# Optimization experiments

Measured on AMD Instinct MI355X. Metric: run time of the kernel, lower is better.

The kernel has to match this reference:

```python
"""Hybrid streaming-encoder trunk.

DEPTH layers, each: RMSNorm -> one combined input projection whose columns are split among four
parallel token mixers (A: chunk-band attention with clipped relative-position bias, B: multi-head latent
attention with decoupled rotary key, C: forgetting attention, D: Conformer convolution module) ->
per-branch projection to D_MODEL -> per-channel sigmoid-gated sum -> output projection -> residual;
then RMSNorm -> squared-ReLU MLP -> residual. A final RMSNorm closes the trunk.

Inputs: x (BATCH, SEQ, D_MODEL) float32, positions (BATCH, SEQ) int32 (absolute stream positions, used
by the rotary key of mixer B), per-layer parameters stacked on a leading DEPTH axis.
Output: (BATCH, SEQ, D_MODEL).
"""
import jax, jax.numpy as jnp
from jax import lax
import numpy as np

D_MODEL = 1024
BATCH = 4
SEQ = 4096
DEPTH = 2

CHUNK = 64
Q_BLOCK = 128
HEAD_DIM = 64
NORM_EPS = 1e-6

A_HEADS = 4
A_W = A_HEADS * HEAD_DIM
A_LEFT_CHUNKS = 8
A_MAX_REL = 128

B_HEADS = 4
B_Q_LORA = 256
B_KV_LORA = 128
B_NOPE = 64
B_ROPE = 32
B_V = 64
ROPE_THETA = 10000.0

C_HEADS = 4
C_W = C_HEADS * HEAD_DIM
FORGET_BIAS_MEAN = 3.0

CONV_CH = 256
CONV_K = 31

N_BRANCH = 4
BRANCH_W = 256
D_FF = 4 * D_MODEL

IN_SPLITS = (A_W, A_W, A_W,
             B_Q_LORA, B_KV_LORA, B_ROPE,
             C_W, C_W, C_W, C_HEADS,
             CONV_CH, CONV_CH)
IN_COLS = sum(IN_SPLITS)


def _normal(key, shape, scale):
    return scale * jax.random.normal(key, shape, jnp.float32)


def rms_norm(x, g):
    xf = x.astype(jnp.float32)
    y = xf * lax.rsqrt(jnp.mean(xf * xf, axis=-1, keepdims=True) + NORM_EPS)
    return (y * g.astype(jnp.float32)).astype(x.dtype)


def layer_norm(x, g, b):
    xf = x.astype(jnp.float32)
    mu = jnp.mean(xf, axis=-1, keepdims=True)
    xc = xf - mu
    var = jnp.mean(xc * xc, axis=-1, keepdims=True)
    y = xc * lax.rsqrt(var + NORM_EPS) * g.astype(jnp.float32) + b.astype(jnp.float32)
    return y.astype(x.dtype)


def apply_rope(x, positions):
    half = x.shape[-1] // 2
    inv_freq = 1.0 / (ROPE_THETA ** (jnp.arange(half, dtype=jnp.float32) / half))
    ang = positions.astype(jnp.float32)[..., None] * inv_freq
    if x.ndim == 4:
        ang = ang[:, :, None, :]
    cos, sin = jnp.cos(ang), jnp.sin(ang)
    xf = x.astype(jnp.float32)
    x1, x2 = xf[..., :half], xf[..., half:]
    return jnp.concatenate([x1 * cos - x2 * sin, x2 * cos + x1 * sin], axis=-1).astype(x.dtype)


def chunk_band_attention(q, k, v, rel_table):
    """Each chunk of CHUNK queries attends to its own chunk and the A_LEFT_CHUNKS previous chunks.
    q, k, v: (B, S, H, D); rel_table: (H, 2*A_MAX_REL+1). Returns (B, S, H, D)."""
    b, s, h, d = q.shape
    nc = s // CHUNK
    w = A_LEFT_CHUNKS + 1
    qc = q.reshape(b, nc, CHUNK, h, d)

    def band(t):
        tc = t.reshape(b, nc, CHUNK, h, t.shape[-1])
        tp = jnp.pad(tc, ((0, 0), (A_LEFT_CHUNKS, 0), (0, 0), (0, 0), (0, 0)))
        return jnp.concatenate([tp[:, j:j + nc] for j in range(w)], axis=2)

    kb, vb = band(k), band(v)
    key_chunk = jnp.arange(nc)[:, None] + jnp.arange(w)[None, :] - A_LEFT_CHUNKS
    valid = jnp.repeat(key_chunk >= 0, CHUNK, axis=1)
    rel = (jnp.arange(CHUNK)[:, None] + A_LEFT_CHUNKS * CHUNK) - jnp.arange(w * CHUNK)[None, :]
    rel_idx = jnp.clip(rel, -A_MAX_REL, A_MAX_REL) + A_MAX_REL
    bias = rel_table[:, rel_idx].astype(jnp.float32)
    scores = jnp.einsum('bcqhd,bckhd->bchqk', qc, kb).astype(jnp.float32) * (d ** -0.5)
    scores = scores + bias[None, None]
    scores = jnp.where(valid[None, :, None, None, :], scores, -jnp.inf)
    p = jax.nn.softmax(scores, axis=-1).astype(v.dtype)
    out = jnp.einsum('bchqk,bckhd->bcqhd', p, vb)
    return out.reshape(b, s, h, -1)


def block_causal_attention(q, k, v, causal_unit, log_forget_cum=None):
    """Dense softmax attention swept in Q_BLOCK query blocks. Key s is visible to query t iff
    s // causal_unit <= t // causal_unit (causal_unit=CHUNK: chunk-causal, 1: per-frame causal).
    If log_forget_cum (B, S, H) is given, logits get F[t] - F[s] = sum_{s<j<=t} log f_j.
    q, k: (B, S, H, Dk); v: (B, S, H, Dv). Returns (B, S, H, Dv)."""
    b, s, h, dk = q.shape
    nb = s // Q_BLOCK
    scale = dk ** -0.5
    key_unit = jnp.arange(s) // causal_unit
    qb = q.reshape(b, nb, Q_BLOCK, h, dk).swapaxes(0, 1)
    starts = jnp.arange(nb) * Q_BLOCK

    def attend(q_blk, start, f_blk):
        sc = jnp.einsum('bqhd,bkhd->bhqk', q_blk, k).astype(jnp.float32) * scale
        if f_blk is not None:
            f_k = log_forget_cum.transpose(0, 2, 1)[:, :, None, :]
            sc = sc + f_blk.transpose(0, 2, 1)[..., None] - f_k
        q_unit = (start + jnp.arange(Q_BLOCK)) // causal_unit
        mask = key_unit[None, :] <= q_unit[:, None]
        sc = jnp.where(mask[None, None], sc, -jnp.inf)
        p = jax.nn.softmax(sc, axis=-1).astype(v.dtype)
        return jnp.einsum('bhqk,bkhd->bqhd', p, v)

    if log_forget_cum is None:
        out = lax.map(lambda xs: attend(xs[0], xs[1], None), (qb, starts))
    else:
        fb = log_forget_cum.reshape(b, nb, Q_BLOCK, h).swapaxes(0, 1)
        out = lax.map(lambda xs: attend(xs[0], xs[1], xs[2]), (qb, starts, fb))
    return out.swapaxes(0, 1).reshape(b, s, h, -1)


def hybrid_layer(x, positions, g_mix, w_in, w_gate, b_gate, rel_bias, g_q_lat, w_uq, g_kv_lat, w_ukv,
                 b_forget, w_dw, b_dw, g_conv_ln, b_conv_ln, w_branch, w_o, g_ffn, w_up, w_down):
    b, s, _ = x.shape
    h = rms_norm(x, g_mix)
    split_points = [int(i) for i in np.cumsum(IN_SPLITS)[:-1]]
    (a_q, a_k, a_v, b_qlat, b_kvlat, b_krope,
     c_q, c_k, c_v, c_f, d_val, d_gate) = jnp.split(h @ w_in, split_points, axis=-1)

    def heads(t, n):
        return t.reshape(b, s, n, -1)

    out_a = chunk_band_attention(heads(a_q, A_HEADS), heads(a_k, A_HEADS), heads(a_v, A_HEADS), rel_bias)

    q = (rms_norm(b_qlat, g_q_lat) @ w_uq).reshape(b, s, B_HEADS, B_NOPE + B_ROPE)
    q = jnp.concatenate([q[..., :B_NOPE], apply_rope(q[..., B_NOPE:], positions)], axis=-1)
    kv = (rms_norm(b_kvlat, g_kv_lat) @ w_ukv).reshape(b, s, B_HEADS, B_NOPE + B_V)
    k_rot = apply_rope(b_krope, positions)
    k = jnp.concatenate([kv[..., :B_NOPE],
                         jnp.broadcast_to(k_rot[:, :, None, :], (b, s, B_HEADS, B_ROPE))], axis=-1)
    out_b = block_causal_attention(q, k, kv[..., B_NOPE:], CHUNK)

    log_f = jax.nn.log_sigmoid(c_f.astype(jnp.float32) + b_forget.astype(jnp.float32))
    f_cum = jnp.cumsum(log_f, axis=1)
    out_c = block_causal_attention(heads(c_q, C_HEADS), heads(c_k, C_HEADS), heads(c_v, C_HEADS), 1, f_cum)

    u = d_val * jax.nn.sigmoid(d_gate)
    u = lax.conv_general_dilated(u, w_dw[:, None, :], window_strides=(1,), padding=[(CONV_K - 1, 0)],
                                 dimension_numbers=('NWC', 'WIO', 'NWC'),
                                 feature_group_count=CONV_CH) + b_dw
    out_d = jax.nn.silu(layer_norm(u, g_conv_ln, b_conv_ln))

    branches = jnp.stack([out_a.reshape(b, s, BRANCH_W), out_b.reshape(b, s, BRANCH_W),
                          out_c.reshape(b, s, BRANCH_W), out_d], axis=2)
    proj = jnp.einsum('bsnc,ncd->bsnd', branches, w_branch)
    gates = jax.nn.sigmoid(h @ w_gate + b_gate).reshape(b, s, N_BRANCH, D_MODEL)
    x = x + jnp.sum(gates * proj, axis=2) @ w_o

    hf = rms_norm(x, g_ffn)
    x = x + jnp.square(jax.nn.relu(hf @ w_up)) @ w_down
    return x


def setup_inputs(seed: int = 0) -> dict:
    key = jax.random.key(seed)
    ks = jax.random.split(key, 24)
    L = DEPTH
    x = _normal(ks[0], (BATCH, SEQ, D_MODEL), 1.0)
    offset = jax.random.randint(ks[1], (BATCH, 1), 0, 4 * SEQ, dtype=jnp.int32)
    positions = offset + jnp.arange(SEQ, dtype=jnp.int32)[None, :]
    return dict(
        x=x,
        positions=positions,
        g_mix=1.0 + _normal(ks[2], (L, D_MODEL), 0.05),
        w_in=_normal(ks[3], (L, D_MODEL, IN_COLS), D_MODEL ** -0.5),
        w_gate=_normal(ks[4], (L, D_MODEL, N_BRANCH * D_MODEL), D_MODEL ** -0.5),
        b_gate=_normal(ks[5], (L, N_BRANCH * D_MODEL), 0.02),
        rel_bias=_normal(ks[6], (L, A_HEADS, 2 * A_MAX_REL + 1), 0.2),
        g_q_lat=1.0 + _normal(ks[7], (L, B_Q_LORA), 0.05),
        w_uq=_normal(ks[8], (L, B_Q_LORA, B_HEADS * (B_NOPE + B_ROPE)), B_Q_LORA ** -0.5),
        g_kv_lat=1.0 + _normal(ks[9], (L, B_KV_LORA), 0.05),
        w_ukv=_normal(ks[10], (L, B_KV_LORA, B_HEADS * (B_NOPE + B_V)), B_KV_LORA ** -0.5),
        b_forget=FORGET_BIAS_MEAN + _normal(ks[11], (L, C_HEADS), 0.5),
        w_dw=_normal(ks[12], (L, CONV_K, CONV_CH), CONV_K ** -0.5),
        b_dw=_normal(ks[13], (L, CONV_CH), 0.02),
        g_conv_ln=1.0 + _normal(ks[14], (L, CONV_CH), 0.05),
        b_conv_ln=_normal(ks[15], (L, CONV_CH), 0.02),
        w_branch=_normal(ks[16], (L, N_BRANCH, BRANCH_W, D_MODEL), BRANCH_W ** -0.5),
        w_o=_normal(ks[17], (L, D_MODEL, D_MODEL), D_MODEL ** -0.5),
        g_ffn=1.0 + _normal(ks[18], (L, D_MODEL), 0.05),
        w_up=_normal(ks[19], (L, D_MODEL, D_FF), D_MODEL ** -0.5),
        w_down=_normal(ks[20], (L, D_FF, D_MODEL), D_FF ** -0.5),
        g_final=1.0 + _normal(ks[21], (D_MODEL,), 0.05),
    )


def reference(x, positions, g_mix, w_in, w_gate, b_gate, rel_bias, g_q_lat, w_uq, g_kv_lat, w_ukv,
              b_forget, w_dw, b_dw, g_conv_ln, b_conv_ln, w_branch, w_o, g_ffn, w_up, w_down, g_final):
    for l in range(DEPTH):
        x = hybrid_layer(x, positions, g_mix[l], w_in[l], w_gate[l], b_gate[l], rel_bias[l],
                         g_q_lat[l], w_uq[l], g_kv_lat[l], w_ukv[l], b_forget[l], w_dw[l], b_dw[l],
                         g_conv_ln[l], b_conv_ln[l], w_branch[l], w_o[l], g_ffn[l], w_up[l], w_down[l])
    return rms_norm(x, g_final)
```

## Files before the change

kernel.hip:

```cpp
#include <hip/hip_runtime.h>
#include <hip/hip_cooperative_groups.h>
#include <cstdio>
#include <cstdint>
namespace cg = cooperative_groups;

#define LAS __attribute__((address_space(3)))
typedef unsigned short bf16_t;
typedef short bf16x8 __attribute__((ext_vector_type(8)));
typedef short s16x4 __attribute__((ext_vector_type(4)));
typedef float f32x4 __attribute__((ext_vector_type(4)));
typedef float f32x16 __attribute__((ext_vector_type(16)));
typedef unsigned u32x4 __attribute__((ext_vector_type(4)));
typedef unsigned u32x2 __attribute__((ext_vector_type(2)));
typedef float f32x2_t __attribute__((ext_vector_type(2)));
typedef __bf16 bf16x2_t __attribute__((ext_vector_type(2)));

constexpr int NB = 4, SEQ = 4096, DM = 1024, TOK = NB * SEQ, DFF = 4096, INC = 2468, PLD = 2560;
constexpr int C_AQ = 0, C_AK = 256, C_AV = 512, C_BQL = 768, C_BKVL = 1024, C_BKR = 1152, C_CQ = 1184, C_CK = 1440, C_CV = 1696, C_CF = 1952, C_DV = 1956, C_DG = 2212;
constexpr float LOG2E = 1.4426950408889634f;
constexpr float EPS = 1e-6f;
constexpr size_t MiB = 1u << 20;
constexpr size_t WS_W1T = 4 * MiB, WS_W2T = 12 * MiB, WS_XN = 20 * MiB, WS_PROJ = 52 * MiB, WS_XA = 52 * MiB, WS_H = 116 * MiB;
constexpr size_t WS_QKVB = 132 * MiB, WS_MIXED = 132 * MiB, WS_BR = 164 * MiB, WS_LAT = 196 * MiB, WS_U = 208 * MiB;
constexpr size_t WS_WINT = 216 * MiB, WS_WGT = 221 * MiB, WS_WLT = 229 * MiB, WS_WBT = 230 * MiB, WS_WOT = 238 * MiB;
constexpr size_t WS_CTL = 244 * MiB, WS_FCUM = 244 * MiB + 256 * 1024, WS_KROT = 245 * MiB, WS_END = 256 * MiB;
constexpr size_t WS_WINT1 = 251 * MiB, WS_WLT1 = 0, WS_LATSS = 1 * MiB;
constexpr size_t WS_ROWSS = 246 * MiB, ROWSS_STRIDE = (size_t)TOK * 16;
constexpr int LDS_RINV = 131072 + 1024 + 16384;
constexpr int LDS_BYTES = LDS_RINV + 1024;

struct Args {
    const float* x; const int* pos; const float* g_mix; const float* w_in; const float* w_gate; const float* b_gate; const float* rel_bias;
    const float* g_q_lat; const float* w_uq; const float* g_kv_lat; const float* w_ukv; const float* b_forget; const float* w_dw; const float* b_dw;
    const float* g_conv_ln; const float* b_conv_ln; const float* w_branch; const float* w_o; const float* g_ffn; const float* w_up; const float* w_down; const float* g_final;
    float* out; unsigned char* ws;
};

typedef const __attribute__((address_space(4))) Args* cargs_t;
__device__ __forceinline__ cargs_t get_args() { cargs_t p = (cargs_t)__builtin_amdgcn_kernarg_segment_ptr(); asm volatile("" : "+s"(p)); return p; }
__device__ __forceinline__ int fresh_tid() { int t = threadIdx.x; asm volatile("" : "+v"(t)); return t; }
__device__ __forceinline__ float bf2f(unsigned short b) { return __uint_as_float((unsigned)b << 16); }
__device__ __forceinline__ unsigned pk2(float lo, float hi) { f32x2_t v = {lo, hi}; bf16x2_t b = __builtin_convertvector(v, bf16x2_t); return __builtin_bit_cast(unsigned, b); }
__device__ __forceinline__ float lo_f(unsigned w) { return __uint_as_float(w << 16); }
__device__ __forceinline__ float hi_f(unsigned w) { return __uint_as_float(w & 0xffff0000u); }
__device__ __forceinline__ float wave_sum(float v) {
#pragma unroll
    for (int o = 1; o < 64; o <<= 1) v += __shfl_xor(v, o);
    return v;
}
__device__ __forceinline__ float sigmoidf_(float x) { return 1.0f / (1.0f + __expf(-x)); }
#define LDS_WAIT() asm volatile("s_waitcnt lgkmcnt(0)" ::: "memory")
__device__ __forceinline__ float row_rinv(const float* slots, int row, int fq) {
    const f32x4 a = *(const f32x4*)(slots + (size_t)row * 16 + 4 * fq);
    float s = (a.x + a.y) + (a.z + a.w);
    s += __shfl_xor(s, 16); s += __shfl_xor(s, 32);
    return __builtin_amdgcn_rsqf(s * (1.0f / 1024.0f) + EPS);
}
__device__ __forceinline__ void fill_rinv_table(LAS unsigned char* lds, const float* slots, int pm) {
    const int t = fresh_tid();
    if (t < 256) { const f32x4* p = (const f32x4*)(slots + (size_t)(pm * 256 + t) * 16); const f32x4 a = p[0], b = p[1], c = p[2], d = p[3];
        const float s = (((a.x + a.y) + (a.z + a.w)) + ((b.x + b.y) + (b.z + b.w))) + (((c.x + c.y) + (c.z + c.w)) + ((d.x + d.y) + (d.z + d.w)));
        ((LAS float*)(lds + LDS_RINV))[t] = __builtin_amdgcn_rsqf(s * (1.0f / 1024.0f) + EPS); }
    __syncthreads();
}
__device__ __forceinline__ float lds_rinv_read(unsigned addr) { float r; asm volatile("ds_read_b32 %0, %1" : "=v"(r) : "v"(addr)); return r; }
namespace pg8 {
constexpr int BM = 256, BK = 64, HALF = 128, HTB = HALF * BK * 2, STAGE_BYTES = 8 * HTB, NXCD = 8, WGM = 8;
__host__ __device__ __forceinline__ int lds_byte(int r, int c) { const int st = (r >> 4) * 2 + (c >> 5), rr = r & 15, cc = c & 31, ob = rr * 64 + cc * 2; return st * 1024 + (ob ^ (((ob >> 9) & 1) << 5)); }
__host__ __device__ __forceinline__ void stage_rc(int b, int& R, int& C) { const int st = b / 1024, sb = b % 1024, swz = sb ^ (((sb >> 9) & 1) << 5); R = (st >> 1) * 16 + swz / 64; C = (st & 1) * 32 + (swz % 64) / 2; }
__host__ __device__ __forceinline__ int perm32(int rho) { const int n = rho >> 4, i = rho & 15; return 8 * (i >> 2) + 4 * n + (i & 3); }

struct Unit { int pm, pn, nt, kind; const char* a; const char* b; };

__device__ __forceinline__ bool tile_of(int L, int nM, int nN, int& pm, int& pn) {
    const int nwg = nM * nN; if (L >= nwg) return false;
    int wgid = L; { const int q = nwg / NXCD, r = nwg % NXCD, xcd = wgid % NXCD, off = wgid / NXCD; wgid = (xcd < r ? xcd * (q + 1) : r * (q + 1) + (xcd - r) * q) + off; }
    const int nig = WGM * nN, gid = wgid / nig, fm = gid * WGM, gsz = (nM - fm) < WGM ? (nM - fm) : WGM;
    pm = fm + ((wgid % nig) % gsz); pn = (wgid % nig) / gsz; return true;
}
struct PlainOrder {
    const char* A; const char* Bt; int lda, ldb, nM, nN, nt, G, c;
    __device__ __forceinline__ bool next(int i, Unit& u) const {
        int pm, pn; if (!tile_of(i * G + c, nM, nN, pm, pn)) return false;
        u.pm = pm; u.pn = pn; u.nt = nt; u.kind = 0; u.a = A + (size_t)pm * 256 * lda * 2; u.b = Bt + (size_t)pn * 256 * ldb * 2; return true;
    }
};
struct GateBranchOrder {
    const char* XN; const char* BR; const char* WgT; const char* WbT; int G, c;
    __device__ __forceinline__ bool next(int i, Unit& u) const {
        const int gi = i >> 3, j = i & 7; int pm, pd; if (!tile_of(gi * G + c, 64, 4, pm, pd)) return false;
        const int n = j >> 1, kind = j & 1; u.pm = pm; u.pn = n * 4 + pd; u.kind = kind;
        if (kind == 0) { u.nt = 16; u.a = XN + (size_t)pm * 256 * 1024 * 2; u.b = WgT + (size_t)u.pn * 256 * 1024 * 2; }
        else { u.nt = 4; u.a = BR + ((size_t)pm * 256 * 1024 + n * 256) * 2; u.b = WbT + ((size_t)u.pn * 256 * 1024 + n * 256) * 2; }
        return true;
    }
};

template <int ACT  , int RS  , bool LATSS = false  > struct EpiBf16 {
    static constexpr bool PERM = true; struct State {};
    bf16_t* O; int ldc; const float* rowss; int pm_tab; unsigned tab; float* latss;
    __device__ __forceinline__ void operator()(const f32x4 (&acc)[2][2][4][2], State&, const Unit& u, int wr, int wc, int fr, int fq) const {
        asm volatile("" : "+v"(fr), "+v"(fq));
        const int row0 = u.pm * BM + wr * 64 + fr, col0 = u.pn * BM + wc * 32 + 8 * fq;
        float rv[2][4];
        if (RS == 1) {
            if (u.pm == pm_tab) {
#pragma unroll
                for (int ai = 0; ai < 2; ++ai)
#pragma unroll
                    for (int m = 0; m < 4; ++m) rv[ai][m] = lds_rinv_read(tab + (unsigned)(wr * 64 + fr + ai * HALF + m * 16) * 4u);
                asm volatile("s_waitcnt lgkmcnt(0)" : "+v"(rv[0][0]), "+v"(rv[0][1]), "+v"(rv[0][2]), "+v"(rv[0][3]), "+v"(rv[1][0]), "+v"(rv[1][1]), "+v"(rv[1][2]), "+v"(rv[1][3]));
            } else {
#pragma unroll
                for (int ai = 0; ai < 2; ++ai)
#pragma unroll
                    for (int m = 0; m < 4; ++m) rv[ai][m] = row_rinv(rowss, row0 + ai * HALF + m * 16, fq);
            }
        }
#pragma unroll
        for (int ai = 0; ai < 2; ++ai)
#pragma unroll
            for (int m = 0; m < 4; ++m) { bf16_t* rowp = O + (size_t)(row0 + ai * HALF + m * 16) * ldc + col0;
                float rinv = 1.f; if (RS == 1) rinv = rv[ai][m];
                if (RS == 2) { const f32x4 a = *(const f32x4*)(latss + (size_t)(row0 + ai * HALF + m * 16) * 8 + (u.pn >= 2 ? 4 : 0));
                    rinv = __builtin_amdgcn_rsqf(((a.x + a.y) + (a.z + a.w)) * (u.pn >= 2 ? (1.0f / 128.0f) : (1.0f / 256.0f)) + EPS); }
                float lss = 0.f;
#pragma unroll
                for (int bj = 0; bj < 2; ++bj) { f32x4 v0 = acc[ai][bj][m][0], v1 = acc[ai][bj][m][1];
                    if (RS) { v0 = v0 * rinv; v1 = v1 * rinv; }
                    if (LATSS) { if (bj == 0 || u.pn == 3) lss += ((v0.x * v0.x + v0.y * v0.y) + (v0.z * v0.z + v0.w * v0.w)) + ((v1.x * v1.x + v1.y * v1.y) + (v1.z * v1.z + v1.w * v1.w)); }
                    if (ACT == 2) {
#pragma unroll
                        for (int e = 0; e < 4; ++e) { const float a0 = fmaxf(v0[e], 0.f), a1 = fmaxf(v1[e], 0.f); v0[e] = a0 * a0; v1[e] = a1 * a1; } }
                    u32x4 w; w.x = pk2(v0[0], v0[1]); w.y = pk2(v0[2], v0[3]); w.z = pk2(v1[0], v1[1]); w.w = pk2(v1[2], v1[3]);
                    *(u32x4*)(rowp + bj * HALF) = w; }
                if (LATSS) { if (u.pn == 3 || u.pn == 4) { lss += __shfl_xor(lss, 16); lss += __shfl_xor(lss, 32);
                    if (fq == 0) latss[(size_t)(row0 + ai * HALF + m * 16) * 8 + (u.pn == 4 ? 4 : 0) + wc] = lss; } } }
    }
};
template <bool BASEF32> struct EpiRes {
    static constexpr bool PERM = true; struct State {};
    const void* base; bf16_t* out; float* rowss;
    __device__ __forceinline__ void operator()(const f32x4 (&acc)[2][2][4][2], State&, const Unit& u, int wr, int wc, int fr, int fq) const {
        asm volatile("" : "+v"(fr), "+v"(fq));
        const int row0 = u.pm * BM + wr * 64 + fr, col0 = u.pn * BM + wc * 32 + 8 * fq;
#pragma unroll
        for (int ai = 0; ai < 2; ++ai) {
            f32x4 bs[4][2][2];
#pragma unroll
            for (int m = 0; m < 4; ++m) { const size_t off = (size_t)(row0 + ai * HALF + m * 16) * 1024 + col0;
#pragma unroll
                for (int bj = 0; bj < 2; ++bj) {
                    if (BASEF32) { bs[m][bj][0] = *(const f32x4*)((const float*)base + off + bj * HALF); bs[m][bj][1] = *(const f32x4*)((const float*)base + off + bj * HALF + 4); }
                    else { const u32x4 w = *(const u32x4*)((const bf16_t*)base + off + bj * HALF);
                        bs[m][bj][0] = (f32x4){lo_f(w.x), hi_f(w.x), lo_f(w.y), hi_f(w.y)}; bs[m][bj][1] = (f32x4){lo_f(w.z), hi_f(w.z), lo_f(w.w), hi_f(w.w)}; } } }
            asm volatile("" ::: "memory");
#pragma unroll
            for (int m = 0; m < 4; ++m) { const int row = row0 + ai * HALF + m * 16; const size_t off = (size_t)row * 1024 + col0; float ss = 0.f;
#pragma unroll
                for (int bj = 0; bj < 2; ++bj) { const f32x4 v0 = bs[m][bj][0] + acc[ai][bj][m][0], v1 = bs[m][bj][1] + acc[ai][bj][m][1];
                    u32x4 w; w.x = pk2(v0[0], v0[1]); w.y = pk2(v0[2], v0[3]); w.z = pk2(v1[0], v1[1]); w.w = pk2(v1[2], v1[3]); *(u32x4*)(out + off + bj * HALF) = w;
                    ss += ((v0.x * v0.x + v0.y * v0.y) + (v0.z * v0.z + v0.w * v0.w)) + ((v1.x * v1.x + v1.y * v1.y) + (v1.z * v1.z + v1.w * v1.w)); }
                ss += __shfl_xor(ss, 16); ss += __shfl_xor(ss, 32); if (fq == 0) rowss[(size_t)row * 16 + u.pn * 4 + wc] = ss; }
            asm volatile("" ::: "memory");
        }
    }
};
struct EpiGateBranch {
    static constexpr bool PERM = true;
    struct State { unsigned g8[2][2][4][2]; };
    bf16_t* mixed; const float* bgate; const float* rowss; LAS unsigned* glds;
    __device__ __forceinline__ void operator()(const f32x4 (&acc)[2][2][4][2], State& st, const Unit& u, int wr, int wc, int fr, int fq) const {
        asm volatile("" : "+v"(fr), "+v"(fq));
        const int rl0 = wr * 64 + fr, cl0 = wc * 32 + 8 * fq, n = u.pn >> 2, pd = u.pn & 3;
        LAS unsigned* gl = glds + (wr * 4 + wc) * 512 + (fq * 16 + fr) * 8;
        if (u.kind == 0) {
            f32x4 bv[2][2];
#pragma unroll
            for (int bj = 0; bj < 2; ++bj)
#pragma unroll
                for (int q = 0; q < 2; ++q) bv[bj][q] = *(const f32x4*)(bgate + u.pn * BM + cl0 + bj * HALF + 4 * q);
#pragma unroll
            for (int ai = 0; ai < 2; ++ai)
#pragma unroll
                for (int m = 0; m < 4; ++m) {
                    const float rinv = row_rinv(rowss, u.pm * BM + rl0 + ai * HALF + m * 16, fq);
#pragma unroll
                    for (int bj = 0; bj < 2; ++bj)
#pragma unroll
                        for (int q = 0; q < 2; ++q) { const f32x4 v = acc[ai][bj][m][q] * rinv + bv[bj][q]; unsigned w = 0u;
#pragma unroll
                            for (int e = 0; e < 4; ++e) w |= (unsigned)(sigmoidf_(v[e]) * 255.0f + 0.5f) << (8 * e);
                            if (ai == 1 && bj == 1) gl[m * 2 + q] = w; else st.g8[ai][bj][m][q] = w; } }
        } else {
#pragma unroll
            for (int ai = 0; ai < 2; ++ai) {
                u32x4 oo[4][2];
#pragma unroll
                for (int m = 0; m < 4; ++m) { const int rl = rl0 + ai * HALF + m * 16; const bf16_t* mp = mixed + (size_t)(u.pm * BM + rl) * 1024 + pd * 256 + cl0;
#pragma unroll
                    for (int bj = 0; bj < 2; ++bj) { oo[m][bj] = (u32x4){0u, 0u, 0u, 0u}; if (n > 0) oo[m][bj] = *(const u32x4*)(mp + bj * HALF); } }
                asm volatile("" ::: "memory");
#pragma unroll
                for (int m = 0; m < 4; ++m) { const int rl = rl0 + ai * HALF + m * 16; bf16_t* mp = mixed + (size_t)(u.pm * BM + rl) * 1024 + pd * 256 + cl0;
#pragma unroll
                    for (int bj = 0; bj < 2; ++bj) { const unsigned g0 = (ai == 1 && bj == 1) ? gl[m * 2] : st.g8[ai][bj][m][0], g1 = (ai == 1 && bj == 1) ? gl[m * 2 + 1] : st.g8[ai][bj][m][1]; const u32x4 o = oo[m][bj]; const f32x4 a0 = acc[ai][bj][m][0] * (1.0f / 255.0f), a1 = acc[ai][bj][m][1] * (1.0f / 255.0f);
                        float v[8];
                        v[0] = fmaf(a0[0], (float)(g0 & 255u), lo_f(o.x)); v[1] = fmaf(a0[1], (float)((g0 >> 8) & 255u), hi_f(o.x)); v[2] = fmaf(a0[2], (float)((g0 >> 16) & 255u), lo_f(o.y)); v[3] = fmaf(a0[3], (float)(g0 >> 24), hi_f(o.y));
                        v[4] = fmaf(a1[0], (float)(g1 & 255u), lo_f(o.z)); v[5] = fmaf(a1[1], (float)((g1 >> 8) & 255u), hi_f(o.z)); v[6] = fmaf(a1[2], (float)((g1 >> 16) & 255u), lo_f(o.w)); v[7] = fmaf(a1[3], (float)(g1 >> 24), hi_f(o.w));
                        u32x4 w; w.x = pk2(v[0], v[1]); w.y = pk2(v[2], v[3]); w.z = pk2(v[4], v[5]); w.w = pk2(v[6], v[7]);
                        *(u32x4*)(mp + bj * HALF) = w; } }
                asm volatile("" ::: "memory");
            }
        }
    }
};

template <class Epi, class Sched>
__device__ __forceinline__ void gemm_phase(LAS unsigned char* lds, const int lda, const int ldb, const Sched& S, const Epi& E) {
    const int tid = fresh_tid(), wid = __builtin_amdgcn_readfirstlane(tid >> 6), lane = tid & 63, wr = wid >> 2, wc = wid & 3, fr = lane & 15, fq = lane >> 4;
    unsigned voffA[2], voffB[2];
#pragma unroll
    for (int i = 0; i < 2; ++i) { int R, C; stage_rc(tid * 16 + i * 8192, R, C); const int Rb = Epi::PERM ? ((R & ~31) + perm32(R & 31)) : R;
        voffA[i] = (unsigned)(R * lda + C) * 2u; voffB[i] = (unsigned)(Rb * ldb + C) * 2u; }
    const size_t kstep = (size_t)(BK * 2);
    const size_t hstepA = (size_t)HALF * lda * 2, hstepB = (size_t)HALF * ldb * 2;
    const unsigned ldsw = (unsigned)wid * 1024u;
    const int aoff = lds_byte(wr * 64 + fr, fq * 8), boff = lds_byte(wc * 32 + fr, fq * 8);
#define PG8_SA(b, h) (((b) * 2 + (h)) * HTB)
#define PG8_SB(b, h) ((4 + (b) * 2 + (h)) * HTB)
#define PG8_STAGE(bufoff, gbase, voff) do { _Pragma("unroll") for (int _i = 0; _i < 2; ++_i) \
        __builtin_amdgcn_global_load_lds((const unsigned*)((const char*)(gbase) + (voff)[_i]), (LAS unsigned*)(lds + (bufoff) + ldsw + _i * 8192), 16, 0, 0); } while (0)
#define PG8_LDA(dst, b, h) do { _Pragma("unroll") for (int m = 0; m < 4; ++m) _Pragma("unroll") for (int k = 0; k < 2; ++k) dst[m][k] = *(const LAS bf16x8*)(lds + PG8_SA(b, h) + aoff + m * 2048 + k * 1024); } while (0)
#define PG8_LDB(dst, b, h) do { _Pragma("unroll") for (int n = 0; n < 2; ++n) _Pragma("unroll") for (int k = 0; k < 2; ++k) dst[n][k] = *(const LAS bf16x8*)(lds + PG8_SB(b, h) + boff + n * 2048 + k * 1024); } while (0)
#define PG8_MMA(ai, bj, At, Bt) do { __builtin_amdgcn_s_setprio(1); _Pragma("unroll") for (int m = 0; m < 4; ++m) _Pragma("unroll") for (int n = 0; n < 2; ++n) _Pragma("unroll") for (int k = 0; k < 2; ++k) \
        acc[ai][bj][m][n] = __builtin_amdgcn_mfma_f32_16x16x32_bf16(Bt[n][k], At[m][k], acc[ai][bj][m][n], 0, 0, 0); __builtin_amdgcn_s_setprio(0); } while (0)
#define PG8_WAIT_V(n) asm volatile("s_waitcnt vmcnt(" #n ")" ::: "memory")
#define PG8_WAIT_L(n) asm volatile("s_waitcnt lgkmcnt(" #n ")" ::: "memory")
#define PG8_BAR __builtin_amdgcn_s_barrier()
#define PG8_SCHED __builtin_amdgcn_sched_barrier(0)
    Unit cur, nxt; int ui = 0;
    if (!S.next(0, cur)) return;
    f32x4 acc[2][2][4][2];
#pragma unroll
    for (int a = 0; a < 2; ++a)
#pragma unroll
        for (int b = 0; b < 2; ++b)
#pragma unroll
            for (int m = 0; m < 4; ++m)
#pragma unroll
                for (int n = 0; n < 2; ++n) acc[a][b][m][n] = (f32x4){0.f, 0.f, 0.f, 0.f};
    bf16x8 At[4][2], B0[2][2], B1[2][2];
    typename Epi::State est;
    const char* cA = cur.a; const char* cB = cur.b;
    PG8_STAGE(PG8_SB(0, 0), cB, voffB); PG8_STAGE(PG8_SB(0, 1), cB + hstepB, voffB); PG8_STAGE(PG8_SA(0, 0), cA, voffA); PG8_STAGE(PG8_SA(0, 1), cA + hstepA, voffA);
    if (wr == 1) PG8_BAR;
    PG8_WAIT_V(2); PG8_BAR;
    PG8_STAGE(PG8_SB(1, 0), cB + kstep, voffB); PG8_STAGE(PG8_SA(1, 0), cA + kstep, voffA); PG8_STAGE(PG8_SB(1, 1), cB + hstepB + kstep, voffB);
    PG8_WAIT_V(6); PG8_BAR;
    for (;;) {
        const bool has_next = S.next(ui + 1, nxt);
        const char* nA = has_next ? nxt.a : cA; const char* nB = has_next ? nxt.b : cB;
        const int nt = cur.nt;
        for (int t = 0; t < nt; t += 2) {
            const bool last = (t == nt - 2);
            const char* a1 = cA + (size_t)(t + 1) * kstep;
            const char* a2 = last ? nA : cA + (size_t)(t + 2) * kstep; const char* b2 = last ? nB : cB + (size_t)(t + 2) * kstep;
            const char* a3 = a2 + kstep; const char* b3 = b2 + kstep;
            PG8_LDB(B0, 0, 0); PG8_LDB(B1, 0, 1); PG8_SCHED; PG8_LDA(At, 0, 0); PG8_STAGE(PG8_SA(1, 1), a1 + hstepA, voffA);
            PG8_WAIT_V(8); PG8_WAIT_L(0); PG8_BAR; PG8_MMA(0, 0, At, B0); PG8_MMA(0, 1, At, B1); PG8_BAR; PG8_SCHED;
            PG8_LDA(At, 0, 1); PG8_STAGE(PG8_SB(0, 0), b2, voffB); PG8_STAGE(PG8_SB(0, 1), b2 + hstepB, voffB); PG8_STAGE(PG8_SA(0, 0), a2, voffA);
            PG8_WAIT_V(8); PG8_WAIT_L(0); PG8_BAR; PG8_MMA(1, 0, At, B0); PG8_MMA(1, 1, At, B1); PG8_BAR; PG8_SCHED;
            PG8_LDB(B0, 1, 0); PG8_LDB(B1, 1, 1); PG8_SCHED; PG8_LDA(At, 1, 0); PG8_STAGE(PG8_SA(0, 1), a2 + hstepA, voffA);
            PG8_WAIT_V(8); PG8_WAIT_L(0); PG8_BAR; PG8_MMA(0, 0, At, B0); PG8_MMA(0, 1, At, B1); PG8_BAR; PG8_SCHED;
            PG8_LDA(At, 1, 1); PG8_STAGE(PG8_SB(1, 0), b3, voffB); PG8_STAGE(PG8_SB(1, 1), b3 + hstepB, voffB); PG8_STAGE(PG8_SA(1, 0), a3, voffA);
            PG8_WAIT_V(8); PG8_WAIT_L(0); PG8_BAR; PG8_MMA(1, 0, At, B0); PG8_MMA(1, 1, At, B1); PG8_BAR; PG8_SCHED;
        }
        if (wr == 0) PG8_BAR;
        E(acc, est, cur, wr, wc, fr, fq);
        if (!has_next) break;
#pragma unroll
        for (int a = 0; a < 2; ++a)
#pragma unroll
            for (int b = 0; b < 2; ++b)
#pragma unroll
                for (int m = 0; m < 4; ++m)
#pragma unroll
                    for (int n = 0; n < 2; ++n) acc[a][b][m][n] = (f32x4){0.f, 0.f, 0.f, 0.f};
        cur = nxt; cA = nA; cB = nB; ++ui;
        if (wr == 1) PG8_BAR;
    }
    PG8_WAIT_V(0);
    PG8_BAR;
#undef PG8_SA
#undef PG8_SB
#undef PG8_STAGE
#undef PG8_LDA
#undef PG8_LDB
#undef PG8_MMA
#undef PG8_WAIT_V
#undef PG8_WAIT_L
#undef PG8_BAR
#undef PG8_SCHED
}
}

namespace att {
constexpr int VP = 144;
typedef short v4i16_t __attribute__((ext_vector_type(4)));
__device__ __forceinline__ int crow(int i, int h) { return (i & 3) + 8 * (i >> 2) + 4 * h; }
__device__ __forceinline__ s16x4 vtr(const LAS unsigned char* p) { return __builtin_bit_cast(s16x4, __builtin_amdgcn_ds_read_tr16_b64_v4i16((LAS v4i16_t*)p)); }
#define MFMA32(a, b, c) __builtin_amdgcn_mfma_f32_32x32x16_bf16((a), (b), (c), 0, 0, 0)

template <int MODE>
__device__ __forceinline__ void unit(int layer, int b, int h, int qb, LAS unsigned char* lds) {
    const cargs_t ap = get_args();
    unsigned char* const ws_ = ap->ws;
    constexpr int DK = MODE == 1 ? 96 : 64, ND = DK / 16, KP = DK * 2 + 16, KBUF = 64 * KP, VBUF = 64 * VP;
// ... 295 lines not shown
#define REP_P3 1
#define REP_P4 1
#define REP_P5 1
#define REP_P6 1
#define REP_P7 1
#define REP_P8 1
#define REP_P9 1
#define REP_P10 1
#define REP_SYNC 0
#define PHASE_BEGIN(R) _Pragma("unroll 1") for (int rep = 0; rep < (R); ++rep) {
#define PHASE_END GRID_BAR(); }
__global__ void __launch_bounds__(512, 2) fwd_megakernel(Args A_unused) {
    extern __shared__ __attribute__((aligned(16))) unsigned char lds_raw[];
    LAS unsigned char* lds = (LAS unsigned char*)lds_raw;
    {
        if (threadIdx.x < 8) ((LAS unsigned*)(lds + LDS_MISC))[threadIdx.x] = 0u;
        __syncthreads();
        const cargs_t ap = get_args();
        if (threadIdx.x == 0) (void)xb_add((unsigned*)(ap->ws + WS_CTL) + CTL_BAR_WORD + XB_XCNT(xb_xcc_id()), 1u);
    }
    cg::this_grid().sync();

#pragma unroll 1
    for (int l = 0; l < 2; ++l) {
        if (l == 0) {
        PHASE_BEGIN(REP_P1)
            const cargs_t ap = get_args(); unsigned char* const ws = ap->ws;
            const int tid = fresh_tid(), lane = tid & 63, wid = __builtin_amdgcn_readfirstlane(tid >> 6), G = gridDim.x, bx = blockIdx.x, gw = bx * 8 + wid, NGW = G * 8;
            LAS float* scr = (LAS float*)(lds + wid * 16384);
            for (int it = gw; it < 1280; it += NGW) win_item(0, it, scr, lane);
            for (int c = bx * 512 + tid; c < 1024 * 48; c += G * 512) wlat_chunk(0, c);
            const float* xin = ap->x; bf16_t* XN = WSP(bf16_t, WS_XN); float* rss = WSP(float, WS_ROWSS);
            for (int m = gw; m < TOK; m += NGW) prenorm_row(xin + (size_t)m * 1024, XN + (size_t)m * 1024, rss + (size_t)m * 16, lane);
        GRID_BAR(); }
        }
        PHASE_BEGIN(REP_P2)
            const cargs_t ap = get_args(); unsigned char* const ws = ap->ws;
            const char* hin = (l == 0) ? WSP(const char, WS_XN) : (const char*)ap->out;
            pg8::PlainOrder S{hin, (l == 0) ? WSP(const char, WS_WINT) : WSP(const char, WS_WINT1), 1024, 1024, 64, 10, 16, (int)gridDim.x, (int)blockIdx.x};
            const float* slots = WSP(const float, WS_ROWSS) + (size_t)(l * 2) * ROWSS_STRIDE;
            pg8::Unit u0; int pm0 = -1; if (S.next(0, u0)) { pm0 = u0.pm; fill_rinv_table(lds, slots, pm0); }
            pg8::EpiBf16<0, 1, true> E{WSP(bf16_t, WS_PROJ), PLD, slots, pm0, (unsigned)(uintptr_t)(lds + LDS_RINV), WSP(float, WS_LATSS)};
            pg8::gemm_phase(lds, 1024, 1024, S, E);
        PHASE_END
        PHASE_BEGIN(REP_P3)
            const cargs_t ap = get_args(); unsigned char* const ws = ap->ws;
            const int tid = fresh_tid(), lane = tid & 63, wid = __builtin_amdgcn_readfirstlane(tid >> 6), G = gridDim.x, bx = blockIdx.x, gw = bx * 8 + wid, NGW = G * 8;
            const bf16_t* PROJ = WSP(const bf16_t, WS_PROJ);
            if (bx < 16) {
                const int b = bx >> 2, h = bx & 3; const float bf = ap->b_forget[l * 4 + h];
                const bf16_t* src = PROJ + ((size_t)b * SEQ + tid * 8) * PLD + C_CF + h;
                float v[8];
#pragma unroll
                for (int i = 0; i < 8; ++i) v[i] = bf2f(src[(size_t)i * PLD]);
#pragma unroll
                for (int i = 0; i < 8; ++i) { v[i] = logsig(v[i] + bf); if (i) v[i] += v[i - 1]; }
                float incl = v[7];
#pragma unroll
                for (int o = 1; o < 64; o <<= 1) { const float u = __shfl_up(incl, o); if (lane >= o) incl += u; }
                LAS float* wtot = (LAS float*)(lds + 131072 + 64);
                if (lane == 63) wtot[wid] = incl;
                __syncthreads();
                float off = incl - v[7];
                for (int w = 0; w < wid; ++w) off += wtot[w];
                float* dst = WSP(float, WS_FCUM) + (size_t)(b * 4 + h) * SEQ + tid * 8;
                f32x4 o0 = {v[0] + off, v[1] + off, v[2] + off, v[3] + off}, o1 = {v[4] + off, v[5] + off, v[6] + off, v[7] + off};
                *(f32x4*)dst = o0; *(f32x4*)(dst + 4) = o1;
            }
            const int* posp = ap->pos;
            bf16_t* KROT = WSP(bf16_t, WS_KROT); bf16_t* U = WSP(bf16_t, WS_U);
            const float invf = exp2f(-(float)(lane & 15) * 0.8304820237218406f);
            for (int t0 = gw * 4; t0 < TOK; t0 += NGW * 4) {
                u32x2 dv4[4], dg4[4]; float x14[4], x24[4], pos4[4];
#pragma unroll
                for (int j = 0; j < 4; ++j) { const bf16_t* row = PROJ + (size_t)(t0 + j) * PLD;
                    dv4[j] = *(const u32x2*)(row + C_DV + 4 * lane); dg4[j] = *(const u32x2*)(row + C_DG + 4 * lane);
                    x14[j] = bf2f(row[C_BKR + (lane & 15)]); x24[j] = bf2f(row[C_BKR + 16 + (lane & 15)]); pos4[j] = (float)posp[t0 + j]; }
#pragma unroll
                for (int j = 0; j < 4; ++j) { const int t = t0 + j;
                    if (lane < 16) {
                        const float ang = pos4[j] * invf, kk = rintf(ang * 0.15915494309189535f);
                        float rem = fmaf(-kk, 6.2831854820251465f, ang); rem = fmaf(kk, 1.7484555e-7f, rem);
                        const float sn = __sinf(rem), cn = __cosf(rem);
                        const unsigned w = pk2(x14[j] * cn - x24[j] * sn, x24[j] * cn + x14[j] * sn);
                        KROT[(size_t)t * 32 + lane] = (bf16_t)(w & 0xffffu); KROT[(size_t)t * 32 + 16 + lane] = (bf16_t)(w >> 16);
                    }
                    {
                        const u32x2 v = dv4[j], gt = dg4[j];
                        u32x2 o; o.x = pk2(lo_f(v.x) * sigmoidf_(lo_f(gt.x)), hi_f(v.x) * sigmoidf_(hi_f(gt.x))); o.y = pk2(lo_f(v.y) * sigmoidf_(lo_f(gt.y)), hi_f(v.y) * sigmoidf_(hi_f(gt.y)));
                        *(u32x2*)(U + (size_t)t * 256 + 4 * lane) = o;
                    }
                }
            }
            { const cargs_t ap2 = get_args(); unsigned char* const ws = ap2->ws;
              pg8::PlainOrder S{WSP(const char, WS_PROJ) + C_BQL * 2, (l == 0) ? WSP(const char, WS_WLT) : WSP(const char, WS_WLT1), PLD, 384, 64, 4, 6, (int)gridDim.x, (int)blockIdx.x};
              pg8::EpiBf16<0, 2> E{WSP(bf16_t, WS_QKVB), 1024, nullptr, -1, 0u, WSP(float, WS_LATSS)};
              pg8::gemm_phase(lds, PLD, 384, S, E); }
        PHASE_END
        PHASE_BEGIN(REP_P5)
            LAS int* wq = (LAS int*)(lds + 131072);
            for (;;) {
                __syncthreads();
                if (threadIdx.x == 0) { const cargs_t ap = get_args(); wq[0] = atomicAdd((int*)(ap->ws + WS_CTL) + 16 * (l * 8 + rep), 1); }
                __syncthreads();
                const int it = wq[0];
                if (it >= 768 + 256 + N_LATE_ITEMS / 16 + (l == 0 ? 80 + 96 : 0)) break;
                if (it >= 768) {
                    const int tidq = fresh_tid(), laneq = tidq & 63, widq = __builtin_amdgcn_readfirstlane(tidq >> 6);
                    if (it < 1024) conv_tokens(l, ((it - 768) * 8 + widq) * 8, laneq);
                    else if (it >= 1024 + N_LATE_ITEMS / 16) {
                        const int e = it - (1024 + N_LATE_ITEMS / 16);
                        if (e < 80) { LAS float* scr = (LAS float*)(lds + widq * 16384); win_item(l + 1, e * 16 + widq * 2, scr, laneq); win_item(l + 1, e * 16 + widq * 2 + 1, scr, laneq); }
                        else wlat_chunk(l + 1, (e - 80) * 512 + tidq);
                    }
                    else { LAS float* scr = (LAS float*)(lds + widq * 16384); const int r0 = (it - 1024) * 16 + widq * 2; late_weight_item(l, r0, scr, laneq); late_weight_item(l, r0 + 1, scr, laneq); }
                    continue;
                }
                int mode, bh, qb;
                if (it >= 384 && it < 640) { const int a = it - 384; mode = 0; bh = a & 15; qb = a >> 4; }
                else { const int k = it < 384 ? it : it - 256; const int lvl = k >> 5, w = k & 31; qb = 15 - lvl; mode = (w < 16) ? 1 : 2; bh = w & 15; }
                if (mode == 0) att::unit<0>(l, bh >> 2, bh & 3, qb, lds);
                else if (mode == 1) att::unit<1>(l, bh >> 2, bh & 3, qb, lds);
                else att::unit<2>(l, bh >> 2, bh & 3, qb, lds);
            }
        PHASE_END
        PHASE_BEGIN(REP_P6)
            const cargs_t ap = get_args(); unsigned char* const ws = ap->ws;
            const char* hin = (l == 0) ? WSP(const char, WS_XN) : (const char*)ap->out;
            pg8::GateBranchOrder S{hin, WSP(const char, WS_BR), WSP(const char, WS_WGT), WSP(const char, WS_WBT), (int)gridDim.x, (int)blockIdx.x};
            pg8::EpiGateBranch E{WSP(bf16_t, WS_MIXED), ap->b_gate + (size_t)l * 4096, WSP(const float, WS_ROWSS) + (size_t)(l * 2) * ROWSS_STRIDE, (LAS unsigned*)(lds + 131072 + 1024)};
            pg8::gemm_phase(lds, 1024, 1024, S, E);
        PHASE_END
        PHASE_BEGIN(REP_P7)
            const cargs_t ap = get_args(); unsigned char* const ws = ap->ws;
            pg8::PlainOrder S{WSP(const char, WS_MIXED), WSP(const char, WS_WOT), 1024, 1024, 64, 4, 16, (int)gridDim.x, (int)blockIdx.x};
            if (l == 0) { pg8::EpiRes<true> E{ap->x, WSP(bf16_t, WS_XA), WSP(float, WS_ROWSS) + (size_t)1 * ROWSS_STRIDE};
                pg8::gemm_phase(lds, 1024, 1024, S, E); }
            else { pg8::EpiRes<false> E{ap->out, WSP(bf16_t, WS_XA), WSP(float, WS_ROWSS) + (size_t)3 * ROWSS_STRIDE};
                pg8::gemm_phase(lds, 1024, 1024, S, E); }
        PHASE_END
        PHASE_BEGIN(REP_P9)
            const cargs_t ap = get_args(); unsigned char* const ws = ap->ws;
            pg8::PlainOrder S{WSP(const char, WS_XA), WSP(const char, WS_W1T), 1024, 1024, 64, 16, 16, (int)gridDim.x, (int)blockIdx.x};
            const float* slots = WSP(const float, WS_ROWSS) + (size_t)(l * 2 + 1) * ROWSS_STRIDE;
            pg8::Unit u0; int pm0 = -1; if (S.next(0, u0)) { pm0 = u0.pm; fill_rinv_table(lds, slots, pm0); }
            pg8::EpiBf16<2, 1> E{WSP(bf16_t, WS_H), 4096, slots, pm0, (unsigned)(uintptr_t)(lds + LDS_RINV), nullptr};
            pg8::gemm_phase(lds, 1024, 1024, S, E);
        PHASE_END
        PHASE_BEGIN(REP_P10)
            const cargs_t ap = get_args(); unsigned char* const ws = ap->ws;
            pg8::PlainOrder S{WSP(const char, WS_H), WSP(const char, WS_W2T), 4096, 4096, 64, 4, 64, (int)gridDim.x, (int)blockIdx.x};
            if (l == 0) { pg8::EpiRes<false> E{WSP(const bf16_t, WS_XA), (bf16_t*)ap->out, WSP(float, WS_ROWSS) + (size_t)2 * ROWSS_STRIDE};
                pg8::gemm_phase(lds, 4096, 4096, S, E); }
            else { pg8::EpiRes<false> E{WSP(const bf16_t, WS_XA), WSP(bf16_t, WS_XN), WSP(float, WS_ROWSS) + (size_t)4 * ROWSS_STRIDE};
                pg8::gemm_phase(lds, 4096, 4096, S, E); }
        PHASE_END
    }
    _Pragma("unroll 1") for (int i = 0; i < REP_SYNC; ++i) GRID_BAR();
    {
        const cargs_t ap = get_args(); unsigned char* const ws = ap->ws;
        const int tid = fresh_tid(), lane = tid & 63, wid = __builtin_amdgcn_readfirstlane(tid >> 6), gw = blockIdx.x * 8 + wid, NGW = gridDim.x * 8;
        float* out = ap->out; const bf16_t* YF = WSP(const bf16_t, WS_XN); const f32x4* gf = (const f32x4*)ap->g_final + lane; const float* rss = WSP(const float, WS_ROWSS) + (size_t)4 * ROWSS_STRIDE;
        for (int m = gw; m < TOK; m += NGW) {
            const float rinv = __builtin_amdgcn_rsqf(wave_sum(lane < 16 ? rss[(size_t)m * 16 + lane] : 0.f) * (1.0f / 1024.0f) + EPS);
            const u32x2* yr = (const u32x2*)(YF + (size_t)m * 1024) + lane; f32x4* orow = (f32x4*)(out + (size_t)m * 1024) + lane;
            u32x2 w[4];
#pragma unroll
            for (int j = 0; j < 4; ++j) w[j] = yr[64 * j];
#pragma unroll
            for (int j = 0; j < 4; ++j) { const f32x4 g4 = gf[64 * j]; orow[64 * j] = (f32x4){lo_f(w[j].x) * rinv * g4.x, hi_f(w[j].x) * rinv * g4.y, lo_f(w[j].y) * rinv * g4.z, hi_f(w[j].y) * rinv * g4.w}; }
        }
    }
}

extern "C" void kernel_launch(void* const* d_in, const int* in_sizes, int n_in, void* d_out, int out_size, void* d_ws, size_t ws_size, hipStream_t stream) {
    static int grid = 0;
    if (grid == 0) {
        if (n_in != 22 || out_size != TOK * DM || ws_size < WS_END) { fprintf(stderr, "kernel_launch: unexpected shapes (n_in %d out %d ws %zu)\n", n_in, out_size, ws_size); grid = -1; return; }
        int dev = 0, cus = 0, per_cu = 0;
        if (hipGetDevice(&dev) != hipSuccess || hipDeviceGetAttribute(&cus, hipDeviceAttributeMultiprocessorCount, dev) != hipSuccess) { grid = -1; return; }
        if (hipFuncSetAttribute((const void*)fwd_megakernel, hipFuncAttributeMaxDynamicSharedMemorySize, LDS_BYTES) != hipSuccess) { fprintf(stderr, "hipFuncSetAttribute failed\n"); grid = -1; return; }
        if (hipOccupancyMaxActiveBlocksPerMultiprocessor(&per_cu, (const void*)fwd_megakernel, 512, LDS_BYTES) != hipSuccess || per_cu < 1) { fprintf(stderr, "occupancy query: %d blocks per CU\n", per_cu); grid = -1; return; }
        grid = cus;
    }
    if (grid < 0) return;
    (void)hipMemsetAsync((char*)d_ws + WS_CTL, 0, 65536, stream);
    Args a{};
    a.x = (const float*)d_in[0]; a.pos = (const int*)d_in[1]; a.g_mix = (const float*)d_in[2]; a.w_in = (const float*)d_in[3]; a.w_gate = (const float*)d_in[4]; a.b_gate = (const float*)d_in[5];
    a.rel_bias = (const float*)d_in[6]; a.g_q_lat = (const float*)d_in[7]; a.w_uq = (const float*)d_in[8]; a.g_kv_lat = (const float*)d_in[9]; a.w_ukv = (const float*)d_in[10];
    a.b_forget = (const float*)d_in[11]; a.w_dw = (const float*)d_in[12]; a.b_dw = (const float*)d_in[13]; a.g_conv_ln = (const float*)d_in[14]; a.b_conv_ln = (const float*)d_in[15];
    a.w_branch = (const float*)d_in[16]; a.w_o = (const float*)d_in[17]; a.g_ffn = (const float*)d_in[18]; a.w_up = (const float*)d_in[19]; a.w_down = (const float*)d_in[20]; a.g_final = (const float*)d_in[21];
    a.out = (float*)d_out; a.ws = (unsigned char*)d_ws;
    void* args[] = {&a};
    hipError_t e = hipLaunchCooperativeKernel((const void*)fwd_megakernel, dim3(grid), dim3(512), args, LDS_BYTES, stream);
    if (e != hipSuccess) fprintf(stderr, "cooperative launch failed: %s (grid %d)\n", hipGetErrorString(e), grid);
}
```

Before: 1.559 ms.

## Fuse final RMSNorm into last down-projection GEMM epilogue via row-tile counters

Moves the final RMSNorm into the epilogue of the last layer's down-projection GEMM. Each tile adds the residual, writes its partial row sum-of-squares, then waits on a per-row-tile atomic counter until all four column tiles have contributed. It then normalizes and writes float32 output directly. This removes the bf16 round trip of the final activations, one grid barrier and a separate normalization pass. In exchange it adds a spin-wait inside the GEMM, which can stall blocks or deadlock if the tiles of one row are not co-scheduled, and the spin has a bail-out cap.

After: 1.555 ms. Within noise of the previous version (-0.3%).

```diff
diff --git a/kernel.hip b/kernel.hip
--- a/kernel.hip
+++ b/kernel.hip
@@ -164,6 +164,53 @@
                 ss += __shfl_xor(ss, 16); ss += __shfl_xor(ss, 32); if (fq == 0) rowss[(size_t)row * 16 + u.pn * 4 + wc] = ss; }
             asm volatile("" ::: "memory");
         }
+    }
+};
+struct EpiFinal {
+    static constexpr bool PERM = true; struct State {};
+    const bf16_t* base; float* out; float* rowss; const float* g; unsigned* cnt;
+    __device__ __forceinline__ void operator()(const f32x4 (&acc_)[2][2][4][2], State&, const Unit& u, int wr, int wc, int fr, int fq) const {
+        asm volatile("" : "+v"(fr), "+v"(fq));
+        f32x4 (&acc)[2][2][4][2] = const_cast<f32x4 (&)[2][2][4][2]>(acc_);
+        const int row0 = u.pm * BM + wr * 64 + fr, col0 = u.pn * BM + wc * 32 + 8 * fq;
+#pragma unroll
+        for (int ai = 0; ai < 2; ++ai) {
+            u32x4 bs[4][2];
+#pragma unroll
+            for (int m = 0; m < 4; ++m) { const size_t off = (size_t)(row0 + ai * HALF + m * 16) * 1024 + col0;
+#pragma unroll
+                for (int bj = 0; bj < 2; ++bj) bs[m][bj] = *(const u32x4*)(base + off + bj * HALF); }
+            asm volatile("" ::: "memory");
+#pragma unroll
+            for (int m = 0; m < 4; ++m) { const int row = row0 + ai * HALF + m * 16; float ss = 0.f;
+#pragma unroll
+                for (int bj = 0; bj < 2; ++bj) { const u32x4 w = bs[m][bj];
+                    const f32x4 v0 = acc[ai][bj][m][0] + (f32x4){lo_f(w.x), hi_f(w.x), lo_f(w.y), hi_f(w.y)}, v1 = acc[ai][bj][m][1] + (f32x4){lo_f(w.z), hi_f(w.z), lo_f(w.w), hi_f(w.w)};
+                    acc[ai][bj][m][0] = v0; acc[ai][bj][m][1] = v1;
+                    ss += ((v0.x * v0.x + v0.y * v0.y) + (v0.z * v0.z + v0.w * v0.w)) + ((v1.x * v1.x + v1.y * v1.y) + (v1.z * v1.z + v1.w * v1.w)); }
+                ss += __shfl_xor(ss, 16); ss += __shfl_xor(ss, 32); if (fq == 0) rowss[(size_t)row * 16 + u.pn * 4 + wc] = ss; }
+        }
+        asm volatile("s_waitcnt vmcnt(0)" ::: "memory"); __builtin_amdgcn_s_barrier(); asm volatile("" ::: "memory");
+        if (threadIdx.x == 0) {
+            __builtin_amdgcn_fence(__ATOMIC_RELEASE, "agent"); asm volatile("s_waitcnt vmcnt(0)" ::: "memory");
+            unsigned* c = cnt + 64 * u.pm;
+            (void)__hip_atomic_fetch_add(c, 1u, __ATOMIC_RELAXED, __HIP_MEMORY_SCOPE_AGENT);
+            unsigned sp = 0;
+            while (__hip_atomic_load(c, __ATOMIC_RELAXED, __HIP_MEMORY_SCOPE_AGENT) < 4u) { __builtin_amdgcn_s_sleep(1); if (++sp > (1u << 16)) break; }
+            __builtin_amdgcn_fence(__ATOMIC_ACQUIRE, "agent"); asm volatile("s_waitcnt vmcnt(0)" ::: "memory");
+        }
+        asm volatile("" ::: "memory"); __builtin_amdgcn_s_barrier(); asm volatile("" ::: "memory");
+        f32x4 gv[2][2];
+#pragma unroll
+        for (int bj = 0; bj < 2; ++bj)
+#pragma unroll
+            for (int q = 0; q < 2; ++q) gv[bj][q] = *(const f32x4*)(g + col0 + bj * HALF + 4 * q);
+#pragma unroll
+        for (int ai = 0; ai < 2; ++ai)
+#pragma unroll
+            for (int m = 0; m < 4; ++m) { const int row = row0 + ai * HALF + m * 16; const float rinv = row_rinv(rowss, row, fq); float* op = out + (size_t)row * 1024 + col0;
+#pragma unroll
+                for (int bj = 0; bj < 2; ++bj) { *(f32x4*)(op + bj * HALF) = acc[ai][bj][m][0] * rinv * gv[bj][0]; *(f32x4*)(op + bj * HALF + 4) = acc[ai][bj][m][1] * rinv * gv[bj][1]; } }
     }
 };
 struct EpiGateBranch {
@@ -765,25 +812,11 @@
             pg8::PlainOrder S{WSP(const char, WS_H), WSP(const char, WS_W2T), 4096, 4096, 64, 4, 64, (int)gridDim.x, (int)blockIdx.x};
             if (l == 0) { pg8::EpiRes<false> E{WSP(const bf16_t, WS_XA), (bf16_t*)ap->out, WSP(float, WS_ROWSS) + (size_t)2 * ROWSS_STRIDE};
                 pg8::gemm_phase(lds, 4096, 4096, S, E); }
-            else { pg8::EpiRes<false> E{WSP(const bf16_t, WS_XA), WSP(bf16_t, WS_XN), WSP(float, WS_ROWSS) + (size_t)4 * ROWSS_STRIDE};
+            else { pg8::EpiFinal E{WSP(const bf16_t, WS_XA), ap->out, WSP(float, WS_ROWSS) + (size_t)4 * ROWSS_STRIDE, ap->g_final, (unsigned*)(ws + WS_CTL) + 8192};
                 pg8::gemm_phase(lds, 4096, 4096, S, E); }
-        PHASE_END
+        if (l == 0) GRID_BAR(); }
     }
     _Pragma("unroll 1") for (int i = 0; i < REP_SYNC; ++i) GRID_BAR();
-    {
-        const cargs_t ap = get_args(); unsigned char* const ws = ap->ws;
-        const int tid = fresh_tid(), lane = tid & 63, wid = __builtin_amdgcn_readfirstlane(tid >> 6), gw = blockIdx.x * 8 + wid, NGW = gridDim.x * 8;
-        float* out = ap->out; const bf16_t* YF = WSP(const bf16_t, WS_XN); const f32x4* gf = (const f32x4*)ap->g_final + lane; const float* rss = WSP(const float, WS_ROWSS) + (size_t)4 * ROWSS_STRIDE;
-        for (int m = gw; m < TOK; m += NGW) {
-            const float rinv = __builtin_amdgcn_rsqf(wave_sum(lane < 16 ? rss[(size_t)m * 16 + lane] : 0.f) * (1.0f / 1024.0f) + EPS);
-            const u32x2* yr = (const u32x2*)(YF + (size_t)m * 1024) + lane; f32x4* orow = (f32x4*)(out + (size_t)m * 1024) + lane;
-            u32x2 w[4];
-#pragma unroll
-            for (int j = 0; j < 4; ++j) w[j] = yr[64 * j];
-#pragma unroll
-            for (int j = 0; j < 4; ++j) { const f32x4 g4 = gf[64 * j]; orow[64 * j] = (f32x4){lo_f(w[j].x) * rinv * g4.x, hi_f(w[j].x) * rinv * g4.y, lo_f(w[j].y) * rinv * g4.z, hi_f(w[j].y) * rinv * g4.w}; }
-        }
-    }
 }
 
 extern "C" void kernel_launch(void* const* d_in, const int* in_sizes, int n_in, void* d_out, int out_size, void* d_ws, size_t ws_size, hipStream_t stream) {
```
